# Optimization experiments

Measured on AMD Instinct MI355X. Metric: run time of the kernel, lower is better.

## Reference

```python
"""Hybrid autoregressive decoder trunk with DEPTH layers. Each layer applies, in order:
  1. macaron half-step SwiGLU FFN (residual weight 1/2)
  2. parallel head-group token mixing: one combined input projection whose columns are split among
     a short gated causal convolution group, an HGRN2 gated linear recurrence group (chunkwise form),
     and an RWKV-7 time-mixing group; the group outputs are concatenated and passed through one output projection
  3. cross-attention (4 heads) into a fixed set of MEM_LEN memory tokens
  4. macaron half-step SwiGLU FFN (residual weight 1/2)
Every sub-layer is pre-normalised with RMSNorm and a final RMSNorm is applied at the end.
Inputs: x (BATCH, SEQ, D_MODEL), mem (BATCH, MEM_LEN, D_MODEL), per-layer parameters stacked on a leading DEPTH axis.
Output: (BATCH, SEQ, D_MODEL).
"""
import jax
import jax.numpy as jnp
from jax import lax

D_MODEL = 1024
BATCH = 8
SEQ = 4096
DEPTH = 4

MEM_LEN = 256
D_FF = 2816
FFN_RES = 0.5
EPS = 1e-6
MIX_W = D_MODEL
CONV_W = D_MODEL // 4
CONV_LEN = 3
HG_HEAD_DIM = 64
HG_W = 3 * D_MODEL // 8
HG_HEADS = HG_W // HG_HEAD_DIM
HG_EXP_CLIP = 80.0
RW_HEAD_DIM = 64
RW_W = MIX_W - CONV_W - HG_W
RW_HEADS = RW_W // RW_HEAD_DIM
RW_DECAY_RANK = 64
RW_A_RANK = 64
RW_G_RANK = 128
RW_PROJ = 3 * RW_W + RW_DECAY_RANK + RW_A_RANK + RW_G_RANK
RW_SPLITS = (RW_W, 2 * RW_W, 3 * RW_W, 3 * RW_W + RW_DECAY_RANK, 3 * RW_W + RW_DECAY_RANK + RW_A_RANK)
RW_DECAY_SCALE = 0.606531
RW_GN_EPS = 64e-5
CONV_PROJ = 3 * CONV_W
HG_PROJ = 4 * HG_W
IN_W = CONV_PROJ + HG_PROJ + RW_PROJ
CHUNK = 64
XA_HEADS = 4
XA_HEAD_DIM = D_MODEL // XA_HEADS


def rmsnorm(x, g):
    xf = x.astype(jnp.float32)
    xf = xf * lax.rsqrt(jnp.mean(xf * xf, axis=-1, keepdims=True) + EPS)
    return (xf * g.astype(jnp.float32)).astype(x.dtype)


def swiglu_ffn(x, w_in, w_out):
    gate, up = jnp.split(x @ w_in, 2, axis=-1)
    return (jax.nn.silu(gate) * up) @ w_out


def short_conv_mixer(p, conv_w, conv_b):
    b_gate, c_gate, x_in = jnp.split(p, 3, axis=-1)
    z = c_gate * x_in
    zc = lax.conv_general_dilated(
        z, conv_w[:, None, :], window_strides=(1,), padding=[(CONV_LEN - 1, 0)],
        dimension_numbers=('NWC', 'WIO', 'NWC'), feature_group_count=CONV_W)
    return b_gate * (zc + conv_b)


def hgrn2_mixer(p, lb, norm_g):
    bsz, seqlen, _ = p.shape
    n_chunks = seqlen // CHUNK
    f32 = jnp.float32
    q, f_logit, i_in, g = jnp.split(p.astype(f32), 4, axis=-1)
    log_f = jax.nn.log_sigmoid(f_logit) + jnp.log1p(lb * jnp.exp(jnp.minimum(-f_logit, HG_EXP_CLIP)))
    k = (1.0 - lb) * jax.nn.sigmoid(-f_logit)
    q = jax.nn.silu(q)

    def to_chunks(t):
        return t.reshape(bsz, n_chunks, CHUNK, HG_HEADS, -1).transpose(1, 0, 3, 2, 4)

    causal = jnp.tril(jnp.ones((CHUNK, CHUNK), dtype=bool))[:, :, None]

    def chunk_step(state, inp):
        qc, kc, vc, lfc = inp
        b = jnp.cumsum(lfc, axis=2)
        o_inter = jnp.einsum('bhtd,bhde->bhte', qc * jnp.exp(b), state)
        diff = b[:, :, :, None, :] - b[:, :, None, :, :]
        dec = jnp.where(causal, jnp.exp(jnp.minimum(diff, 0.0)), 0.0)
        att = jnp.einsum('bhtd,bhsd,bhtsd->bhts', qc, kc, dec)
        o = o_inter + jnp.einsum('bhts,bhse->bhte', att, vc)
        b_last = b[:, :, -1:, :]
        state = (jnp.exp(b_last[:, :, 0, :])[..., None] * state
                 + jnp.einsum('bhsd,bhse->bhde', kc * jnp.exp(b_last - b), vc))
        return state, o

    state0 = jnp.zeros((bsz, HG_HEADS, HG_HEAD_DIM, HG_HEAD_DIM), f32)
    _, o = lax.scan(chunk_step, state0,
                    (to_chunks(q), to_chunks(k), to_chunks(i_in), to_chunks(log_f)))
    o = o.transpose(1, 0, 3, 2, 4).reshape(bsz, seqlen, HG_HEADS, HG_HEAD_DIM)
    o = o * lax.rsqrt(jnp.mean(o * o, axis=-1, keepdims=True) + EPS)
    o = o.reshape(bsz, seqlen, HG_W) * norm_g.astype(f32) * jax.nn.silu(g)
    return o.astype(p.dtype)


def rwkv7_mixer(p, mu, w0, w2, a0, a2, g2, k_k, k_a, r_k, ln_w, ln_b):
    bsz, seqlen, _ = p.shape
    f32 = jnp.float32
    cast = lambda t: t.astype(f32)
    pf = cast(p)
    p_prev = jnp.pad(pf, ((0, 0), (1, 0), (0, 0)))[:, :-1]
    pf = pf + (p_prev - pf) * cast(mu)
    r, k, v, wd, ad, gd = jnp.split(pf, RW_SPLITS, axis=-1)
    log_w = -RW_DECAY_SCALE * jax.nn.sigmoid(cast(w0) + jnp.tanh(wd) @ cast(w2))
    a = jax.nn.sigmoid(cast(a0) + ad @ cast(a2))
    g = jax.nn.sigmoid(gd) @ cast(g2)
    heads = lambda t: t.reshape(bsz, seqlen, RW_HEADS, RW_HEAD_DIM)
    kk = heads(k * cast(k_k))
    kk = kk / jnp.maximum(jnp.sqrt(jnp.sum(kk * kk, axis=-1, keepdims=True)), 1e-12)
    k = k * (1.0 + (a - 1.0) * cast(k_a))
    rh, kh, vh = heads(r), heads(k), heads(v)
    a_vec = -kk
    b_vec = kk * heads(a)
    tm = lambda t: jnp.swapaxes(t, 0, 1)

    def step(state, inp):
        r_t, w_t, k_t, v_t, a_t, b_t = inp
        sa = jnp.einsum('bhij,bhj->bhi', state, a_t)
        state = (state * w_t[:, :, None, :] + sa[..., None] * b_t[:, :, None, :]
                 + v_t[..., None] * k_t[:, :, None, :])
        return state, jnp.einsum('bhij,bhj->bhi', state, r_t)

    state0 = jnp.zeros((bsz, RW_HEADS, RW_HEAD_DIM, RW_HEAD_DIM), f32)
    _, y = lax.scan(step, state0, (tm(rh), tm(heads(jnp.exp(log_w))), tm(kh), tm(vh), tm(a_vec), tm(b_vec)))
    y = jnp.swapaxes(y, 0, 1)
    mean = jnp.mean(y, axis=-1, keepdims=True)
    var = jnp.mean(jnp.square(y - mean), axis=-1, keepdims=True)
    y = ((y - mean) * lax.rsqrt(var + RW_GN_EPS)).reshape(bsz, seqlen, RW_W) * cast(ln_w) + cast(ln_b)
    bonus = jnp.sum(rh * kh * cast(r_k), axis=-1, keepdims=True) * vh
    out = (y + bonus.reshape(bsz, seqlen, RW_W)) * g
    return out.astype(p.dtype)


def memory_cross_attention(h_n, mem_n, wq, wkv, wo):
    bsz, seqlen, _ = h_n.shape
    q = (h_n @ wq).reshape(bsz, seqlen, XA_HEADS, XA_HEAD_DIM)
    mk, mv = jnp.split(mem_n @ wkv, 2, axis=-1)
    mk = mk.reshape(bsz, -1, XA_HEADS, XA_HEAD_DIM)
    mv = mv.reshape(bsz, -1, XA_HEADS, XA_HEAD_DIM)
    s = jnp.einsum('bshd,bmhd->bhsm', q, mk).astype(jnp.float32) * (XA_HEAD_DIM ** -0.5)
    pr = jax.nn.softmax(s, axis=-1).astype(mv.dtype)
    o = jnp.einsum('bhsm,bmhd->bshd', pr, mv).reshape(bsz, seqlen, D_MODEL)
    return o @ wo


def setup_inputs(seed: int = 0) -> dict:
    key = jax.random.key(seed)
    ks = iter(jax.random.split(key, 40))
    nrm = lambda shape, scale: jax.random.normal(next(ks), shape, jnp.float32) * scale
    gain = lambda shape: 1.0 + nrm(shape, 0.02)
    L, D = DEPTH, D_MODEL
    return {
        'x': nrm((BATCH, SEQ, D), 1.0),
        'mem': nrm((BATCH, MEM_LEN, D), 1.0),
        'ffn1_norm': gain((L, D)),
        'ffn1_w_in': nrm((L, D, 2 * D_FF), D ** -0.5),
        'ffn1_w_out': nrm((L, D_FF, D), D_FF ** -0.5),
        'mix_norm': gain((L, D)),
        'w_mix_in': nrm((L, D, IN_W), D ** -0.5),
        'w_mix_out': nrm((L, MIX_W, D), MIX_W ** -0.5),
        'conv_w': nrm((L, CONV_LEN, CONV_W), CONV_LEN ** -0.5),
        'conv_b': nrm((L, CONV_W), 0.02),
        'hgrn_lb_logits': nrm((L, HG_W), 0.1),
        'hgrn_norm': gain((L, HG_W)),
        'rwkv_mu': jax.random.uniform(next(ks), (L, RW_PROJ), jnp.float32),
        'rwkv_w0': nrm((L, RW_W), 0.5),
        'rwkv_w2': nrm((L, RW_DECAY_RANK, RW_W), RW_DECAY_RANK ** -0.5),
        'rwkv_a0': nrm((L, RW_W), 0.1),
        'rwkv_a2': nrm((L, RW_A_RANK, RW_W), RW_A_RANK ** -0.5),
        'rwkv_g2': nrm((L, RW_G_RANK, RW_W), RW_G_RANK ** -0.5),
        'rwkv_k_k': 0.85 + nrm((L, RW_W), 0.05),
        'rwkv_k_a': 1.0 + nrm((L, RW_W), 0.05),
        'rwkv_r_k': nrm((L, RW_HEADS, RW_HEAD_DIM), 0.1),
        'rwkv_ln_w': gain((L, RW_W)),
        'rwkv_ln_b': nrm((L, RW_W), 0.02),
        'xattn_norm': gain((L, D)),
        'mem_norm': gain((L, D)),
        'xattn_wq': nrm((L, D, D), D ** -0.5),
        'xattn_wkv': nrm((L, D, 2 * D), D ** -0.5),
        'xattn_wo': nrm((L, D, D), D ** -0.5),
        'ffn2_norm': gain((L, D)),
        'ffn2_w_in': nrm((L, D, 2 * D_FF), D ** -0.5),
        'ffn2_w_out': nrm((L, D_FF, D), D_FF ** -0.5),
        'final_norm': gain((D,)),
    }


def reference(x, mem, ffn1_norm, ffn1_w_in, ffn1_w_out, mix_norm, w_mix_in, w_mix_out,
              conv_w, conv_b, hgrn_lb_logits, hgrn_norm, rwkv_mu, rwkv_w0, rwkv_w2, rwkv_a0,
              rwkv_a2, rwkv_g2, rwkv_k_k, rwkv_k_a, rwkv_r_k, rwkv_ln_w, rwkv_ln_b,
              xattn_norm, mem_norm, xattn_wq, xattn_wkv, xattn_wo,
              ffn2_norm, ffn2_w_in, ffn2_w_out, final_norm):
    lb_sm = jax.nn.softmax(hgrn_lb_logits.astype(jnp.float32), axis=0)
    lb_all = jnp.maximum(jnp.cumsum(lb_sm, axis=0) - lb_sm[0], 0.0)
    h = x
    for l in range(DEPTH):
        h = h + FFN_RES * swiglu_ffn(rmsnorm(h, ffn1_norm[l]), ffn1_w_in[l], ffn1_w_out[l])
        u = rmsnorm(h, mix_norm[l])
        p = u @ w_mix_in[l]
        p_conv, p_hg, p_rw = jnp.split(p, (CONV_PROJ, CONV_PROJ + HG_PROJ), axis=-1)
        y = jnp.concatenate([
            short_conv_mixer(p_conv, conv_w[l], conv_b[l]),
            hgrn2_mixer(p_hg, lb_all[l], hgrn_norm[l]),
            rwkv7_mixer(p_rw, rwkv_mu[l], rwkv_w0[l], rwkv_w2[l], rwkv_a0[l], rwkv_a2[l],
                        rwkv_g2[l], rwkv_k_k[l], rwkv_k_a[l], rwkv_r_k[l], rwkv_ln_w[l], rwkv_ln_b[l]),
        ], axis=-1)
        h = h + y @ w_mix_out[l]
        h = h + memory_cross_attention(rmsnorm(h, xattn_norm[l]), rmsnorm(mem, mem_norm[l]),
                                       xattn_wq[l], xattn_wkv[l], xattn_wo[l])
        h = h + FFN_RES * swiglu_ffn(rmsnorm(h, ffn2_norm[l]), ffn2_w_in[l], ffn2_w_out[l])
    return rmsnorm(h, final_norm)
```

## Files before the change

kernel.hip:

```cpp
#include <hip/hip_runtime.h>
#include <hip/hip_cooperative_groups.h>
#include <cstdio>
namespace cg = cooperative_groups;

#ifndef MK_PER_PHASE_LAUNCH
#define MK_PER_PHASE_LAUNCH 0
#endif

#ifndef DUP_K
#define DUP_K -1
#endif
#ifndef DUP_SYNC
#define DUP_SYNC 0
#endif
#define LAS __attribute__((address_space(3)))
typedef unsigned short bf16_t;
typedef short bf16x8 __attribute__((ext_vector_type(8)));
typedef float f32x4 __attribute__((ext_vector_type(4)));
typedef float f32x2 __attribute__((ext_vector_type(2)));
typedef unsigned u32x4 __attribute__((ext_vector_type(4)));
typedef unsigned u32x2 __attribute__((ext_vector_type(2)));

constexpr int T = 32768, D = 1024, SEQ = 4096, DFF = 2816, NL = 4;
constexpr int MT = 2048;
// ... 490 lines not shown
            asm volatile("s_waitcnt vmcnt(0)" ::: "memory");
        } else {
            XB_SPIN(xb_ld(&bar[XB_XGEN(b.x)]) == gen, bar);
            __builtin_amdgcn_fence(__ATOMIC_ACQUIRE, "agent");
            asm volatile("s_waitcnt vmcnt(0)" ::: "memory");
        }
    }
    __syncthreads();
}

struct Args { const float* in[32]; float* out; unsigned char* ws; int ph_lo, ph_hi; };
enum { I_X = 0, I_MEM, I_F1N, I_F1IN, I_F1OUT, I_MIXN, I_MIXIN, I_MIXOUT, I_CONVW, I_CONVB, I_LB, I_HGN, I_MU, I_W0, I_W2, I_A0, I_A2, I_G2, I_KK, I_KA, I_RK, I_LNW, I_LNB,
       I_XAN, I_MEMN, I_WQ, I_WKV, I_WO, I_F2N, I_F2IN, I_F2OUT, I_FINN };

__device__ __forceinline__ void transpose_item(const float* W, int N, int k0, int n0, const float* gain, float scale, bf16_t* WT, int ldk, int drow0, LAS float* scr, int lane) {
#pragma unroll
    for (int i = 0; i < 32; ++i) { const int kk = 2 * i + (lane >> 5); const float gk = gain ? gain[k0 + kk] * scale : scale;
        scr[kk * 33 + (lane & 31)] = W[(size_t)(k0 + kk) * N + n0 + (lane & 31)] * gk; }
    asm volatile("s_waitcnt lgkmcnt(0)" ::: "memory");
    const int c = lane & 7;
#pragma unroll
    for (int j = 0; j < 4; ++j) { const int n = (lane >> 3) + 8 * j; const LAS float* s = scr + (8 * c) * 33 + n;
        u32x4 o; o.x = pk2(s[0 * 33], s[1 * 33]); o.y = pk2(s[2 * 33], s[3 * 33]); o.z = pk2(s[4 * 33], s[5 * 33]); o.w = pk2(s[6 * 33], s[7 * 33]);
        *(u32x4*)(WT + (size_t)(drow0 + n) * ldk + k0 + 8 * c) = o; }
    asm volatile("s_waitcnt lgkmcnt(0)" ::: "memory");
}
__device__ __forceinline__ void conv_matrix_item(const float* W, int K, int N, const float* gain, float scale, bf16_t* WT, int mode, int item, LAS float* scr, int lane) {
    const int nblk = N / 32, kb = item / nblk, nb = item % nblk, k0 = 64 * kb, n0 = 32 * nb;
    int drow0 = n0;
    if (mode == 1) { const int up = n0 >= DFF, j0 = up ? n0 - DFF : n0; drow0 = 256 * (j0 / 128) + (j0 % 128) + (up ? 128 : 0); }
    transpose_item(W, N, k0, n0, gain, scale, WT, K, drow0, scr, lane);
}

__device__ __forceinline__ unsigned char* wbuf(const Args& a, int l) { return (l & 1) ? (unsigned char*)a.out + ((size_t)64 << 20) : a.ws; }
__device__ __forceinline__ void phase_convert_layer(const Args& a, LAS unsigned char* lds, int l, int first, int nblk) {
    const int tid = opaque_tid(), lane = tid & 63, wave = tid >> 6;
    LAS float* scr = (LAS float*)(lds + wave * 16384);
    const int gw = ((int)blockIdx.x - first) * 8 + wave, NGW = nblk * 8;
    unsigned char* ws = wbuf(a, l);
    constexpr int I_FIN = 16 * 176, I_FOUT = 44 * 32, I_MIN = 16 * 116, I_SQ = 16 * 32;
    constexpr int NITEMS = 2 * I_FIN + 2 * I_FOUT + I_MIN + 2 * I_SQ;
    for (int it = gw; it < NITEMS; it += NGW) {
        int r = it;
        if (r < I_FIN) { conv_matrix_item(a.in[I_F1IN] + (size_t)l * D * 2 * DFF, D, 2 * DFF, a.in[I_F1N] + l * D, 1.0f, (bf16_t*)(ws + W_FFN1_IN), 1, r, scr, lane); continue; } r -= I_FIN;
        if (r < I_FIN) { conv_matrix_item(a.in[I_F2IN] + (size_t)l * D * 2 * DFF, D, 2 * DFF, a.in[I_F2N] + l * D, 1.0f, (bf16_t*)(ws + W_FFN2_IN), 1, r, scr, lane); continue; } r -= I_FIN;
        if (r < I_FOUT) { conv_matrix_item(a.in[I_F1OUT] + (size_t)l * DFF * D, DFF, D, nullptr, 1.0f, (bf16_t*)(ws + W_FFN1_OUT), 0, r, scr, lane); continue; } r -= I_FOUT;
        if (r < I_FOUT) { conv_matrix_item(a.in[I_F2OUT] + (size_t)l * DFF * D, DFF, D, nullptr, 1.0f, (bf16_t*)(ws + W_FFN2_OUT), 0, r, scr, lane); continue; } r -= I_FOUT;
        if (r < I_MIN) { conv_matrix_item(a.in[I_MIXIN] + (size_t)l * D * INW, D, INW, a.in[I_MIXN] + l * D, 1.0f, (bf16_t*)(ws + W_MIX_IN), 0, r, scr, lane); continue; } r -= I_MIN;
        if (r < I_SQ) { conv_matrix_item(a.in[I_MIXOUT] + (size_t)l * D * D, D, D, nullptr, 1.0f, (bf16_t*)(ws + W_MIX_OUT), 0, r, scr, lane); continue; } r -= I_SQ;
        conv_matrix_item(a.in[I_WO] + (size_t)l * D * D, D, D, nullptr, 1.0f, (bf16_t*)(ws + W_O), 0, r, scr, lane);
    }
    {
        const float* wq = a.in[I_WQ] + (size_t)l * D * D; const float* gq = a.in[I_XAN] + l * D; bf16_t* wqn = (bf16_t*)(ws + W_Q);
        for (int idx = ((int)blockIdx.x - first) * 512 + tid; idx < D * D / 4; idx += nblk * 512) {
            const f32x4 v = *((const f32x4*)wq + idx) * (gq[idx >> 8] * 0.0625f);
            u32x2 w; w.x = pk2(v.x, v.y); w.y = pk2(v.z, v.w);
            *((u32x2*)wqn + idx) = w;
        }
    }
    bf16_t* lr = (bf16_t*)(ws + W_LR);
    const float* w2 = a.in[I_W2] + (size_t)l * 64 * 384; const float* a2 = a.in[I_A2] + (size_t)l * 64 * 384; const float* g2 = a.in[I_G2] + (size_t)l * 128 * 384;
    for (int idx = ((int)blockIdx.x - first) * 512 + tid; idx < LRWP * 256; idx += nblk * 512) {
        const int n = idx >> 8, k = idx & 255; float v = 0.f;
        if (n < 384) { if (k < 64) v = w2[k * 384 + n]; }
        else if (n < 768) { if (k >= 64 && k < 128) v = a2[(k - 64) * 384 + (n - 384)]; }
        else if (n < 1152) { if (k >= 128) v = g2[(k - 128) * 384 + (n - 768)]; }
        lr[idx] = (bf16_t)f2bf(v);
    }
}

__device__ __forceinline__ float lb_value(const float* lbl, int l, int c) {
    const float z0 = lbl[c], z1 = lbl[384 + c], z2 = lbl[768 + c], z3 = lbl[1152 + c];
    const float m = fmaxf(fmaxf(z0, z1), fmaxf(z2, z3));
    const float e0 = expf(z0 - m), e1 = expf(z1 - m), e2 = expf(z2 - m), e3 = expf(z3 - m);
    const float inv = 1.0f / ((e0 + e1) + (e2 + e3));
    float cs = 0.f;
    if (l >= 1) cs += e1 * inv;
    if (l >= 2) cs += e2 * inv;
    if (l >= 3) cs += e3 * inv;
    return fmaxf(cs, 0.f);
}
__device__ __forceinline__ void phase_setup(const Args& a, LAS unsigned char* lds) {
    const int tid = opaque_tid(), lane = tid & 63, wave = tid >> 6;
    const int gw = blockIdx.x * 8 + wave, NGW = gridDim.x * 8;
    unsigned char* ws = a.ws;
    bf16_t* hb = (bf16_t*)(ws + WS_HB); float* ssq = (float*)(ws + WS_SSQ);
    for (int row = gw; row < T; row += 2 * NGW) {
        const int row2 = (row + NGW < T) ? row + NGW : row;
        const f32x4* xr = (const f32x4*)(a.in[I_X] + (size_t)row * D) + lane;
        const f32x4* xr2 = (const f32x4*)(a.in[I_X] + (size_t)row2 * D) + lane;
        f32x4 v[4], v2[4];
#pragma unroll
        for (int j = 0; j < 4; ++j) { v[j] = xr[64 * j]; v2[j] = xr2[64 * j]; }
        u32x2* hbr = (u32x2*)(hb + (size_t)row * D) + lane;
        u32x2* hbr2 = (u32x2*)(hb + (size_t)row2 * D) + lane;
        float s = 0.f, s2 = 0.f;
#pragma unroll
        for (int j = 0; j < 4; ++j) {
            s += (v[j].x * v[j].x + v[j].y * v[j].y) + (v[j].z * v[j].z + v[j].w * v[j].w);
            s2 += (v2[j].x * v2[j].x + v2[j].y * v2[j].y) + (v2[j].z * v2[j].z + v2[j].w * v2[j].w);
            u32x2 w; w.x = pk2(v[j].x, v[j].y); w.y = pk2(v[j].z, v[j].w); hbr[64 * j] = w;
            u32x2 w2; w2.x = pk2(v2[j].x, v2[j].y); w2.y = pk2(v2[j].z, v2[j].w); hbr2[64 * j] = w2;
        }
        s = wave_sum(s); s2 = wave_sum(s2);
        if (lane < 4) { ssq[(size_t)row * 4 + lane] = (lane == 0) ? s : 0.f; ssq[(size_t)row2 * 4 + lane] = (lane == 0) ? s2 : 0.f; }
    }
    bf16_t* memh = (bf16_t*)(ws + WS_S1 + S1_MEMH);
    for (int row = gw; row < MT; row += NGW) {
        const f32x4* xr = (const f32x4*)(a.in[I_MEM] + (size_t)row * D) + lane;
        u32x2* o = (u32x2*)(memh + (size_t)row * D) + lane;
        f32x4 v[4]; float s = 0.f;
#pragma unroll
        for (int j = 0; j < 4; ++j) { v[j] = xr[64 * j]; s += (v[j].x * v[j].x + v[j].y * v[j].y) + (v[j].z * v[j].z + v[j].w * v[j].w); }
        const float rs = rsqrtf(wave_sum(s) * (1.0f / 1024.0f) + EPS);
#pragma unroll
        for (int j = 0; j < 4; ++j) { u32x2 w; w.x = pk2(v[j].x * rs, v[j].y * rs); w.y = pk2(v[j].z * rs, v[j].w * rs); o[64 * j] = w; }
    }
    if (blockIdx.x == 0) for (int i = tid; i < NL * 384; i += 512) ((float*)(ws + WS_LB))[i] = lb_value(a.in[I_LB], i / 384, i % 384);
    phase_convert_layer(a, lds, 0, 0, (int)gridDim.x);
    LAS float* scr = (LAS float*)(lds + wave * 16384);
    bf16_t* wkvT = (bf16_t*)(ws + WS_S1 + S1_WKV);
    constexpr int I_KV = 16 * 64;
    for (int it = gw; it < NL * I_KV; it += NGW) {
        const int l = it / I_KV, r = it % I_KV;
        conv_matrix_item(a.in[I_WKV] + (size_t)l * D * 2048, D, 2048, a.in[I_MEMN] + l * D, 1.0f, wkvT + (size_t)l * 2048 * D, 0, r, scr, lane);
    }
}

__device__ __forceinline__ void phase_prep(const Args& a, int l) {
    const int tid = opaque_tid(), lane = tid & 63, wave = tid >> 6;
    const int gw = blockIdx.x * 8 + wave, NGW = gridDim.x * 8;
    const bf16_t* p = (const bf16_t*)(a.ws + WS_S1); bf16_t* lrin = (bf16_t*)(a.ws + WS_LRIN);
    const f32x4 mu = *(const f32x4*)(a.in[I_MU] + (size_t)l * 1408 + 1152 + 4 * lane);
    for (int tk = gw; tk < T; tk += NGW) {
        const bf16_t* src = p + (size_t)tk * INW + PC_RW + 1152 + 4 * lane;
        const u32x2 c = *(const u32x2*)src;
        u32x2 pv = (u32x2){0u, 0u};
        if ((tk & (SEQ - 1)) != 0) pv = *(const u32x2*)(src - INW);
        float x[4] = {bflo(c.x), bfhi(c.x), bflo(c.y), bfhi(c.y)};
        const float xp[4] = {bflo(pv.x), bfhi(pv.x), bflo(pv.y), bfhi(pv.y)};
#pragma unroll
        for (int j = 0; j < 4; ++j) { x[j] = x[j] + (xp[j] - x[j]) * mu[j];
            if (lane < 16) x[j] = tanh_f(x[j]); else if (lane >= 32) x[j] = sigm(x[j]); }
        u32x2 w; w.x = pk2(x[0], x[1]); w.y = pk2(x[2], x[3]);
        *(u32x2*)(lrin + (size_t)tk * 256 + 4 * lane) = w;
    }
}

constexpr int CH = 32;
#define LDS_BARRIER() do { asm volatile("s_waitcnt lgkmcnt(0)" ::: "memory"); __builtin_amdgcn_s_barrier(); asm volatile("" ::: "memory"); } while (0)
__device__ __forceinline__ void scan_unit(const Args& a, LAS unsigned char* lds, int l, int b, int h, int qt) {
    const int tid = opaque_tid(), tok = tid >> 4, q = tid & 15, rl = (tid & 255) >> 4;
    const bool is_rw = __builtin_amdgcn_readfirstlane(tid >> 8) == 0;
    LAS float* L = (LAS float*)lds;
    LAS float* RA = L; LAS float* RB = L + 2048; LAS float* RW = L + 4096; LAS float* RK = L + 6144; LAS float* RR = L + 8192; LAS float* RV = L + 10240;
    LAS float* HQ = L + 10752; LAS float* HF = L + 12800; LAS float* HK = L + 14848; LAS float* HV = L + 16896;
    LAS float* YR = L + 17408; LAS float* YH = L + 17920;
    const bf16_t* p = (const bf16_t*)(a.ws + WS_S1); const bf16_t* lr = (const bf16_t*)(a.ws + WS_LROUT); bf16_t* yraw = (bf16_t*)a.out;
    const float* mu = a.in[I_MU] + (size_t)l * 1408;
    const int c4 = h * 64 + 4 * q, cv = h * 64 + qt * 16 + q;
    const f32x4 mu_r = *(const f32x4*)(mu + c4), mu_k = *(const f32x4*)(mu + 384 + c4);
    const float mu_v = mu[768 + cv];
    const f32x4 kkp = *(const f32x4*)(a.in[I_KK] + l * 384 + c4), kap = *(const f32x4*)(a.in[I_KA] + l * 384 + c4);
    f32x2 S01 = (f32x2){0.f, 0.f}, S23 = (f32x2){0.f, 0.f};
    const bool up4 = __builtin_amdgcn_update_dpp(0, q, 0x124, 0xF, 0xF, true) == (q ^ 4);
    const size_t tb = (size_t)b * SEQ;
    u32x2 r_c, r_p, k_c, k_p, lw_c, a_c, q_c, z_c; bf16_t v_c, v_p, hv_c;
#define SC_LOAD(t0) do { const size_t tg = tb + (t0) + tok; const bf16_t* pr = p + tg * INW; \
        r_c = *(const u32x2*)(pr + PC_RW + c4); k_c = *(const u32x2*)(pr + PC_RW + 384 + c4); v_c = pr[PC_RW + 768 + cv]; \
        if ((t0) + tok != 0) { r_p = *(const u32x2*)(pr - INW + PC_RW + c4); k_p = *(const u32x2*)(pr - INW + PC_RW + 384 + c4); v_p = pr[PC_RW + 768 + cv - INW]; } \
        else { r_p = (u32x2){0u, 0u}; k_p = (u32x2){0u, 0u}; v_p = 0; } \
        lw_c = *(const u32x2*)(lr + tg * LRW + c4); a_c = *(const u32x2*)(lr + tg * LRW + 384 + c4); \
        q_c = *(const u32x2*)(pr + PC_HG + c4); z_c = *(const u32x2*)(pr + PC_HG + 384 + c4); hv_c = pr[PC_HG + 768 + cv]; } while (0)
    SC_LOAD(0);
    for (int c = 0; c < SEQ / CH; ++c) {
        {
            const float rc[4] = {bflo(r_c.x), bfhi(r_c.x), bflo(r_c.y), bfhi(r_c.y)}, rp[4] = {bflo(r_p.x), bfhi(r_p.x), bflo(r_p.y), bfhi(r_p.y)};
            const float kc[4] = {bflo(k_c.x), bfhi(k_c.x), bflo(k_c.y), bfhi(k_c.y)}, kp[4] = {bflo(k_p.x), bfhi(k_p.x), bflo(k_p.y), bfhi(k_p.y)};
            const float lw[4] = {bflo(lw_c.x), bfhi(lw_c.x), bflo(lw_c.y), bfhi(lw_c.y)}, av[4] = {bflo(a_c.x), bfhi(a_c.x), bflo(a_c.y), bfhi(a_c.y)};
            f32x4 rs, ks, kk, A, B, W, Kq;
            float n2 = 0.f;
#pragma unroll
            for (int j = 0; j < 4; ++j) { rs[j] = rc[j] + (rp[j] - rc[j]) * mu_r[j]; ks[j] = kc[j] + (kp[j] - kc[j]) * mu_k[j]; kk[j] = ks[j] * kkp[j]; n2 += kk[j] * kk[j]; }
            n2 = sum16(n2);
            const float inv = rsqrtf(fmaxf(n2, 1e-24f));
#pragma unroll
            for (int j = 0; j < 4; ++j) { const float kn = kk[j] * inv; A[j] = -kn; B[j] = kn * av[j]; W[j] = __expf(lw[j]); Kq[j] = ks[j] * (1.0f + (av[j] - 1.0f) * kap[j]); }
            *(LAS f32x4*)(RA + tok * 64 + 4 * q) = A; *(LAS f32x4*)(RB + tok * 64 + 4 * q) = B; *(LAS f32x4*)(RW + tok * 64 + 4 * q) = W;
            *(LAS f32x4*)(RK + tok * 64 + 4 * q) = Kq; *(LAS f32x4*)(RR + tok * 64 + 4 * q) = rs;
            const float v0 = __uint_as_float((unsigned)v_c << 16), vp0 = __uint_as_float((unsigned)v_p << 16);
            RV[tok * 16 + q] = v0 + (vp0 - v0) * mu_v;
        }
        {
            const f32x4 Q = (f32x4){bflo(q_c.x), bfhi(q_c.x), bflo(q_c.y), bfhi(q_c.y)}, Kx = (f32x4){bflo(z_c.x), bfhi(z_c.x), bflo(z_c.y), bfhi(z_c.y)};
            *(LAS f32x4*)(HQ + tok * 64 + 4 * q) = Q; *(LAS f32x4*)(HK + tok * 64 + 4 * q) = Kx;
            HV[tok * 16 + q] = __uint_as_float((unsigned)hv_c << 16);
        }
        LDS_BARRIER();
        if (c + 1 < SEQ / CH) SC_LOAD((c + 1) * CH);
        if (is_rw) {
            f32x4 A = *(const LAS f32x4*)(RA + 4 * q), B = *(const LAS f32x4*)(RB + 4 * q), W = *(const LAS f32x4*)(RW + 4 * q);
            f32x4 Kq = *(const LAS f32x4*)(RK + 4 * q), R = *(const LAS f32x4*)(RR + 4 * q);
            float v = RV[rl];
#pragma unroll 1
            for (int t0 = 0; t0 < CH; t0 += 16) {
                float yp[16];
#pragma unroll
                for (int i = 0; i < 16; ++i) {
                    const int tn = (t0 + i + 1) * 64 + 4 * q;
                    const f32x4 nA = *(const LAS f32x4*)(RA + tn), nB = *(const LAS f32x4*)(RB + tn), nW = *(const LAS f32x4*)(RW + tn);
                    const f32x4 nK = *(const LAS f32x4*)(RK + tn), nR = *(const LAS f32x4*)(RR + tn);
                    const float nv = RV[(t0 + i + 1) * 16 + rl];
                    __builtin_amdgcn_sched_barrier(0);
                    f32x2 d = S01 * A.xy; d = S23 * A.zw + d;
                    const float sa = sum16(d.x + d.y);
                    const f32x2 vv = (f32x2){v, v}, sv = (f32x2){sa, sa};
                    const f32x2 t01 = S01 * W.xy + vv * Kq.xy, t23 = S23 * W.zw + vv * Kq.zw;
                    S01 = sv * B.xy + t01; S23 = sv * B.zw + t23;
                    f32x2 e = S01 * R.xy; e = S23 * R.zw + e;
                    yp[i] = e.x + e.y;
                    A = nA; B = nB; W = nW; Kq = nK; R = nR; v = nv;
                }
                YR[(t0 + q) * 16 + rl] = reduce_scatter16(yp, q, up4);
            }
        } else {
            f32x4 Q = *(const LAS f32x4*)(HQ + 4 * q), Kx = *(const LAS f32x4*)(HK + 4 * q);
            float v = HV[rl];
#pragma unroll 1
            for (int t0 = 0; t0 < CH; t0 += 16) {
                float op[16];
#pragma unroll
                for (int i = 0; i < 16; ++i) {
                    const int tn = (t0 + i + 1) * 64 + 4 * q;
                    const f32x4 nQ = *(const LAS f32x4*)(HQ + tn), nK = *(const LAS f32x4*)(HK + tn);
                    const float nv = HV[(t0 + i + 1) * 16 + rl];
                    __builtin_amdgcn_sched_barrier(0);
                    const f32x2 vv = (f32x2){v, v};
                    S01 = Kx.xy * (vv - S01) + S01; S23 = Kx.zw * (vv - S23) + S23;
                    f32x2 e = S01 * Q.xy; e = S23 * Q.zw + e;
                    op[i] = e.x + e.y;
                    Q = nQ; Kx = nK; v = nv;
                }
                YH[(t0 + q) * 16 + rl] = reduce_scatter16(op, q, up4);
            }
        }
        LDS_BARRIER();
        {
            const int tk2 = (tid & 255) >> 3, pr2 = tid & 7;
            const f32x2 yy = *(const LAS f32x2*)((is_rw ? YR : YH) + tk2 * 16 + 2 * pr2);
            *(unsigned*)(yraw + (tb + (size_t)c * CH + tk2) * 768 + (is_rw ? 384 : 0) + h * 64 + qt * 16 + 2 * pr2) = pk2(yy.x, yy.y);
        }
    }
#undef SC_LOAD
    LDS_BARRIER();
}
__device__ __forceinline__ void phase_scan(const Args& a, LAS unsigned char* lds, int l) {
    for (int s = blockIdx.x; s < 192; s += gridDim.x) scan_unit(a, lds, l, s / 24, (s % 24) >> 2, s & 3);
    if (l + 1 < NL) {
        const int first = gridDim.x > 192 ? 192 : 0;
        if ((int)blockIdx.x >= first) phase_convert_layer(a, lds, l + 1, first, (int)gridDim.x - first);
    }
}

__device__ __forceinline__ f32x4 ld4bf(const bf16_t* p) { const u32x2 w = *(const u32x2*)p; return (f32x4){bflo(w.x), bfhi(w.x), bflo(w.y), bfhi(w.y)}; }
__device__ __forceinline__ void st4bf(bf16_t* p, f32x4 v) { u32x2 w; w.x = pk2(v.x, v.y); w.y = pk2(v.z, v.w); *(u32x2*)p = w; }
__device__ __forceinline__ f32x4 cvt4bf(u32x2 w) { return (f32x4){bflo(w.x), bfhi(w.x), bflo(w.y), bfhi(w.y)}; }
__device__ __forceinline__ void phase_post(const Args& a, int l) {
    const int tid = opaque_tid(), q = tid & 15, wave = __builtin_amdgcn_readfirstlane(tid >> 6), sub4 = (tid >> 4) & 3;
    const bf16_t* p = (const bf16_t*)(a.ws + WS_S1); const bf16_t* lr = (const bf16_t*)(a.ws + WS_LROUT); const bf16_t* yraw = (const bf16_t*)a.out;
    bf16_t* y = (bf16_t*)(a.ws + WS_YQ);
    const int it0 = blockIdx.x, nit = T / 2, dit = gridDim.x;
    const u32x2 Z = (u32x2){0u, 0u};
    if (wave < 2) {
        const int i = wave * 4 + sub4, sub = i >> 2, c = (i & 3) * 64 + 4 * q;
        const float* cw = a.in[I_CONVW] + (size_t)l * 768;
        const f32x4 w0 = *(const f32x4*)(cw + c), w1 = *(const f32x4*)(cw + 256 + c), w2 = *(const f32x4*)(cw + 512 + c), cb = *(const f32x4*)(a.in[I_CONVB] + l * 256 + c);
        u32x2 bg, c0, x0, c1, x1, c2, x2;
#define CV_LOAD(it) do { const int tk = 2 * (it) + sub, t = tk & (SEQ - 1); const bf16_t* pr = p + (size_t)tk * INW + c; \
            bg = *(const u32x2*)pr; c0 = *(const u32x2*)(pr + 256); x0 = *(const u32x2*)(pr + 512); \
            if (t >= 1) { c1 = *(const u32x2*)(pr - INW + 256); x1 = *(const u32x2*)(pr - INW + 512); } else { c1 = Z; x1 = Z; } \
            if (t >= 2) { c2 = *(const u32x2*)(pr - 2 * INW + 256); x2 = *(const u32x2*)(pr - 2 * INW + 512); } else { c2 = Z; x2 = Z; } } while (0)
        CV_LOAD(it0);
        for (int it = it0; it < nit; it += dit) {
            const f32x4 fb = cvt4bf(bg), z0 = cvt4bf(c0) * cvt4bf(x0), z1 = cvt4bf(c1) * cvt4bf(x1), z2 = cvt4bf(c2) * cvt4bf(x2);
            if (it + dit < nit) CV_LOAD(it + dit);
            st4bf(y + (size_t)(2 * it + sub) * D + c, fb * ((w0 * z2 + w1 * z1 + w2 * z0) + cb));
        }
#undef CV_LOAD
    } else if (wave < 5) {
        const int i = (wave - 2) * 4 + sub4, sub = i >= 6 ? 1 : 0, c = (i - 6 * sub) * 64 + 4 * q;
        const f32x4 hn = *(const f32x4*)(a.in[I_HGN] + l * 384 + c);
        u32x2 ro, rg;
#define HG_LOAD(it) do { const int tk = 2 * (it) + sub; ro = *(const u32x2*)(yraw + (size_t)tk * 768 + c); rg = *(const u32x2*)(p + (size_t)tk * INW + PC_HG + 1152 + c); } while (0)
        HG_LOAD(it0);
        for (int it = it0; it < nit; it += dit) {
            const f32x4 o = cvt4bf(ro), g = cvt4bf(rg);
            if (it + dit < nit) HG_LOAD(it + dit);
            const float ms = sum16((o.x * o.x + o.y * o.y) + (o.z * o.z + o.w * o.w)) * (1.0f / 64.0f);
            const float rs = rsqrtf(ms + EPS);
            st4bf(y + (size_t)(2 * it + sub) * D + 256 + c, o * rs * hn * g);
        }
#undef HG_LOAD
    } else {
        const int i = (wave - 5) * 4 + sub4, sub = i >= 6 ? 1 : 0, c = (i - 6 * sub) * 64 + 4 * q;
        const float* mu = a.in[I_MU] + (size_t)l * 1408;
        const f32x4 mur = *(const f32x4*)(mu + c), muk = *(const f32x4*)(mu + 384 + c), muv = *(const f32x4*)(mu + 768 + c);
        const f32x4 ka = *(const f32x4*)(a.in[I_KA] + l * 384 + c), rk = *(const f32x4*)(a.in[I_RK] + l * 384 + c);
        const f32x4 lnw = *(const f32x4*)(a.in[I_LNW] + l * 384 + c), lnb = *(const f32x4*)(a.in[I_LNB] + l * 384 + c);
        u32x2 ry, rr, rrp, rkk, rkp, rv, rvp, ra, rg;
#define RW_LOAD(it) do { const int tk = 2 * (it) + sub, t = tk & (SEQ - 1); const bf16_t* pr = p + (size_t)tk * INW + PC_RW + c; \
            ry = *(const u32x2*)(yraw + (size_t)tk * 768 + 384 + c); rr = *(const u32x2*)pr; rkk = *(const u32x2*)(pr + 384); rv = *(const u32x2*)(pr + 768); \
            if (t >= 1) { rrp = *(const u32x2*)(pr - INW); rkp = *(const u32x2*)(pr - INW + 384); rvp = *(const u32x2*)(pr - INW + 768); } else { rrp = Z; rkp = Z; rvp = Z; } \
            ra = *(const u32x2*)(lr + (size_t)tk * LRW + 384 + c); rg = *(const u32x2*)(lr + (size_t)tk * LRW + 768 + c); } while (0)
        RW_LOAD(it0);
        for (int it = it0; it < nit; it += dit) {
            const f32x4 yv = cvt4bf(ry), av = cvt4bf(ra), g = cvt4bf(rg);
            f32x4 r = cvt4bf(rr), k = cvt4bf(rkk), v = cvt4bf(rv);
            r = r + (cvt4bf(rrp) - r) * mur; k = k + (cvt4bf(rkp) - k) * muk; v = v + (cvt4bf(rvp) - v) * muv;
            if (it + dit < nit) RW_LOAD(it + dit);
            float s1 = (yv.x + yv.y) + (yv.z + yv.w), bs = 0.f;
#pragma unroll
            for (int jj = 0; jj < 4; ++jj) bs += r[jj] * (k[jj] * (1.0f + (av[jj] - 1.0f) * ka[jj])) * rk[jj];
            sum16x2(s1, bs);
            const f32x4 d = yv - s1 * (1.0f / 64.0f);
            const float var = sum16((d.x * d.x + d.y * d.y) + (d.z * d.z + d.w * d.w)) * (1.0f / 64.0f);
            const float rs = rsqrtf(var + 64e-5f);
            st4bf(y + (size_t)(2 * it + sub) * D + 640 + c, ((d * rs * lnw + lnb) + v * bs) * g);
        }
#undef RW_LOAD
    }
}

__device__ __forceinline__ void phase_final(const Args& a) {
    const int tid = opaque_tid(), lane = tid & 63, wave = tid >> 6;
    const int gw = blockIdx.x * 8 + wave, NGW = gridDim.x * 8;
    const bf16_t* hb = (const bf16_t*)(a.ws + WS_HB);
    const f32x4* gn = (const f32x4*)(a.in[I_FINN]) + lane;
    const f32x4 g0 = gn[0], g1 = gn[64], g2 = gn[128], g3 = gn[192];
    for (int row = gw; row < T; row += 2 * NGW) {
        const int row2 = (row + NGW < T) ? row + NGW : row;
        const u32x2* hr = (const u32x2*)(hb + (size_t)row * D) + lane;
        const u32x2* hr2 = (const u32x2*)(hb + (size_t)row2 * D) + lane;
        u32x2 w[4], w2[4];
#pragma unroll
        for (int j = 0; j < 4; ++j) { w[j] = hr[64 * j]; w2[j] = hr2[64 * j]; }
        f32x4 v[4], v2[4]; float s = 0.f, s2 = 0.f;
#pragma unroll
        for (int j = 0; j < 4; ++j) {
            v[j] = (f32x4){bflo(w[j].x), bfhi(w[j].x), bflo(w[j].y), bfhi(w[j].y)}; v2[j] = (f32x4){bflo(w2[j].x), bfhi(w2[j].x), bflo(w2[j].y), bfhi(w2[j].y)};
            s += (v[j].x * v[j].x + v[j].y * v[j].y) + (v[j].z * v[j].z + v[j].w * v[j].w);
            s2 += (v2[j].x * v2[j].x + v2[j].y * v2[j].y) + (v2[j].z * v2[j].z + v2[j].w * v2[j].w);
        }
        const float rs = rsqrtf(wave_sum(s) * (1.0f / 1024.0f) + EPS), rs2 = rsqrtf(wave_sum(s2) * (1.0f / 1024.0f) + EPS);
        f32x4* orow = (f32x4*)(a.out + (size_t)row * D) + lane;
        f32x4* orow2 = (f32x4*)(a.out + (size_t)row2 * D) + lane;
        orow[0] = v[0] * rs * g0; orow[64] = v[1] * rs * g1; orow[128] = v[2] * rs * g2; orow[192] = v[3] * rs * g3;
        orow2[0] = v2[0] * rs2 * g0; orow2[64] = v2[1] * rs2 * g1; orow2[128] = v2[2] * rs2 * g2; orow2[192] = v2[3] * rs2 * g3;
    }
}

#ifdef DIS_MISC
#define MISC(x) do {} while (0)
#else
#define MISC(x) x
#endif
enum { K_NONE = 0, K_BF16, K_SWIGLU, K_RESID, K_LOWRANK, K_SOFTMAX, K_MEMKV };
__global__ void __launch_bounds__(512) mk_fwd(Args a) {
    extern __shared__ __attribute__((aligned(16))) unsigned char lds_raw[];
    LAS unsigned char* lds = (LAS unsigned char*)lds_raw;
    cg::grid_group grid = cg::this_grid();
    unsigned char* ws = a.ws;
    float* ssq = (float*)(ws + WS_SSQ);
    bf16_t* hb = (bf16_t*)(ws + WS_HB);
    if (threadIdx.x < 2) ((volatile LAS unsigned*)(lds + LDS_MISC))[threadIdx.x] = 0u;
    __syncthreads();
    const XcdBarrier xbar = xcd_barrier_post((unsigned*)(ws + WS_CTL), (volatile LAS unsigned*)(lds + LDS_MISC));
    for (int ph = a.ph_lo; ph < a.ph_hi; ++ph) {
      const int kk = (ph >= 2 && ph < NPH - 1) ? (ph - 2) % 12 : -1;
      const int nrep = (kk == 5) ? 2 : ((DUP_K >= 0 && kk == DUP_K) ? 2 : 1);
      for (int rep = 0; rep < nrep; ++rep) {
        int kind = K_NONE;
        Gemm g; g.A = nullptr; g.Bt = nullptr; g.M = T; g.N = D; g.K = D; g.lda = D; g.ldb = D;
        g.aHi = 0xffffffffu; g.aLo = 0; g.aPn = 0; g.bPn = 0xffffffffu; g.bHi = 0; g.bLo = 0; g.aSh = 0; g.aMsk = 0; g.bSh = 0; g.bMsk = 0;
        bf16_t* o1 = nullptr; int ldc = D, ncols = D, emode = 0; const float* rs_ssq = nullptr; float alpha = 1.0f;
        int l = 0, sG = (int)gridDim.x, sC = (int)blockIdx.x;
#ifdef DIS_MISC
        if (ph == 0) { }
#else
        if (ph == 0) { phase_setup(a, lds); }
#endif
        else if (ph == 1) {
            kind = K_MEMKV; g.A = (const bf16_t*)(ws + WS_S1 + S1_MEMH); g.Bt = (const bf16_t*)(ws + WS_S1 + S1_WKV); g.M = MT; g.N = 8192;
#ifdef DIS_MISC
        } else if (ph == NPH - 1) { }
#else
        } else if (ph == NPH - 1) { phase_final(a); }
#endif
        else {
            l = (ph - 2) / 12; const int k = kk;
            const unsigned char* wb = wbuf(a, l);
            bf16_t* Mt = (bf16_t*)(ws + WS_LRIN);
            bf16_t* PWt = (bf16_t*)((unsigned char*)a.out + ((size_t)112 << 20));
            switch (k) {
            case 0: case 10: kind = K_SWIGLU; g.A = hb; g.Bt = (const bf16_t*)(wb + (k == 0 ? W_FFN1_IN : W_FFN2_IN)); g.N = 2 * DFF; o1 = (bf16_t*)(ws + WS_S1); break;
            case 1: case 11: kind = K_RESID; g.A = (const bf16_t*)(ws + WS_S1); g.Bt = (const bf16_t*)(wb + (k == 1 ? W_FFN1_OUT : W_FFN2_OUT)); g.K = DFF; g.lda = DFF; g.ldb = DFF; alpha = 0.5f; break;
            case 2: kind = K_BF16; g.A = hb; g.Bt = (const bf16_t*)(wb + W_MIX_IN); g.N = INWP; o1 = (bf16_t*)(ws + WS_S1); ldc = INW; ncols = INW; rs_ssq = ssq; emode = 1; break;
// ... 83 lines not shown
```

Baseline: 9.284 ms.

## Double-buffer scan chunk LDS staging to drop one barrier per chunk

The scan unit now keeps two LDS buffers. While the recurrence runs on chunk c, the next chunk's preprocessed operands are filled into the other buffer and the loads for chunk c+2 are issued. The writeout of chunk c-1 is deferred into the next iteration, so each chunk needs one barrier instead of two, and the fill work overlaps the serial scan. It also removes the unused HF region. The cost is double the LDS footprint (32K floats, 128KB), which may limit occupancy and could clash with other phases' LDS budgets.

Result: no change. 9.172 ms (median of 2 runs) (-1.2%).

```diff
diff --git a/kernel.hip b/kernel.hip
--- a/kernel.hip
+++ b/kernel.hip
@@ -666,10 +666,8 @@
 __device__ __forceinline__ void scan_unit(const Args& a, LAS unsigned char* lds, int l, int b, int h, int qt) {
     const int tid = opaque_tid(), tok = tid >> 4, q = tid & 15, rl = (tid & 255) >> 4;
     const bool is_rw = __builtin_amdgcn_readfirstlane(tid >> 8) == 0;
+    constexpr int oRA = 0, oRB = 2048, oRW = 4096, oRK = 6144, oRR = 8192, oRV = 10240, oHQ = 10752, oHK = 12800, oHV = 14848, oYR = 15360, oYH = 15872, BUFF = 16384;
     LAS float* L = (LAS float*)lds;
-    LAS float* RA = L; LAS float* RB = L + 2048; LAS float* RW = L + 4096; LAS float* RK = L + 6144; LAS float* RR = L + 8192; LAS float* RV = L + 10240;
-    LAS float* HQ = L + 10752; LAS float* HF = L + 12800; LAS float* HK = L + 14848; LAS float* HV = L + 16896;
-    LAS float* YR = L + 17408; LAS float* YH = L + 17920;
     const bf16_t* p = (const bf16_t*)(a.ws + WS_S1); const bf16_t* lr = (const bf16_t*)(a.ws + WS_LROUT); bf16_t* yraw = (bf16_t*)a.out;
     const float* mu = a.in[I_MU] + (size_t)l * 1408;
     const int c4 = h * 64 + 4 * q, cv = h * 64 + qt * 16 + q;
@@ -686,45 +684,48 @@
         else { r_p = (u32x2){0u, 0u}; k_p = (u32x2){0u, 0u}; v_p = 0; } \
         lw_c = *(const u32x2*)(lr + tg * LRW + c4); a_c = *(const u32x2*)(lr + tg * LRW + 384 + c4); \
         q_c = *(const u32x2*)(pr + PC_HG + c4); z_c = *(const u32x2*)(pr + PC_HG + 384 + c4); hv_c = pr[PC_HG + 768 + cv]; } while (0)
+#define SC_FILL(LB) do { \
+        const float rc[4] = {bflo(r_c.x), bfhi(r_c.x), bflo(r_c.y), bfhi(r_c.y)}, rp[4] = {bflo(r_p.x), bfhi(r_p.x), bflo(r_p.y), bfhi(r_p.y)}; \
+        const float kc[4] = {bflo(k_c.x), bfhi(k_c.x), bflo(k_c.y), bfhi(k_c.y)}, kp[4] = {bflo(k_p.x), bfhi(k_p.x), bflo(k_p.y), bfhi(k_p.y)}; \
+        const float lw[4] = {bflo(lw_c.x), bfhi(lw_c.x), bflo(lw_c.y), bfhi(lw_c.y)}, av[4] = {bflo(a_c.x), bfhi(a_c.x), bflo(a_c.y), bfhi(a_c.y)}; \
+        f32x4 rs, ks, kk, A, B, W, Kq; float n2 = 0.f; \
+        _Pragma("unroll") for (int j = 0; j < 4; ++j) { rs[j] = rc[j] + (rp[j] - rc[j]) * mu_r[j]; ks[j] = kc[j] + (kp[j] - kc[j]) * mu_k[j]; kk[j] = ks[j] * kkp[j]; n2 += kk[j] * kk[j]; } \
+        n2 = sum16(n2); \
+        const float inv = rsqrtf(fmaxf(n2, 1e-24f)); \
+        _Pragma("unroll") for (int j = 0; j < 4; ++j) { const float kn = kk[j] * inv; A[j] = -kn; B[j] = kn * av[j]; W[j] = __expf(lw[j]); Kq[j] = ks[j] * (1.0f + (av[j] - 1.0f) * kap[j]); } \
+        *(LAS f32x4*)((LB) + oRA + tok * 64 + 4 * q) = A; *(LAS f32x4*)((LB) + oRB + tok * 64 + 4 * q) = B; *(LAS f32x4*)((LB) + oRW + tok * 64 + 4 * q) = W; \
+        *(LAS f32x4*)((LB) + oRK + tok * 64 + 4 * q) = Kq; *(LAS f32x4*)((LB) + oRR + tok * 64 + 4 * q) = rs; \
+        const float v0 = __uint_as_float((unsigned)v_c << 16), vp0 = __uint_as_float((unsigned)v_p << 16); \
+        (LB)[oRV + tok * 16 + q] = v0 + (vp0 - v0) * mu_v; \
+        const f32x4 Q = (f32x4){bflo(q_c.x), bfhi(q_c.x), bflo(q_c.y), bfhi(q_c.y)}, Kx = (f32x4){bflo(z_c.x), bfhi(z_c.x), bflo(z_c.y), bfhi(z_c.y)}; \
+        *(LAS f32x4*)((LB) + oHQ + tok * 64 + 4 * q) = Q; *(LAS f32x4*)((LB) + oHK + tok * 64 + 4 * q) = Kx; \
+        (LB)[oHV + tok * 16 + q] = __uint_as_float((unsigned)hv_c << 16); } while (0)
+#define SC_WRITEOUT(cc) do { const LAS float* YB = L + ((cc) & 1) * BUFF; const int tk2 = (tid & 255) >> 3, pr2 = tid & 7; \
+        const f32x2 yy = *(const LAS f32x2*)(YB + (is_rw ? oYR : oYH) + tk2 * 16 + 2 * pr2); \
+        *(unsigned*)(yraw + (tb + (size_t)(cc) * CH + tk2) * 768 + (is_rw ? 384 : 0) + h * 64 + qt * 16 + 2 * pr2) = pk2(yy.x, yy.y); } while (0)
+    constexpr int NCH = SEQ / CH;
     SC_LOAD(0);
-    for (int c = 0; c < SEQ / CH; ++c) {
-        {
-            const float rc[4] = {bflo(r_c.x), bfhi(r_c.x), bflo(r_c.y), bfhi(r_c.y)}, rp[4] = {bflo(r_p.x), bfhi(r_p.x), bflo(r_p.y), bfhi(r_p.y)};
-            const float kc[4] = {bflo(k_c.x), bfhi(k_c.x), bflo(k_c.y), bfhi(k_c.y)}, kp[4] = {bflo(k_p.x), bfhi(k_p.x), bflo(k_p.y), bfhi(k_p.y)};
-            const float lw[4] = {bflo(lw_c.x), bfhi(lw_c.x), bflo(lw_c.y), bfhi(lw_c.y)}, av[4] = {bflo(a_c.x), bfhi(a_c.x), bflo(a_c.y), bfhi(a_c.y)};
-            f32x4 rs, ks, kk, A, B, W, Kq;
-            float n2 = 0.f;
-#pragma unroll
-            for (int j = 0; j < 4; ++j) { rs[j] = rc[j] + (rp[j] - rc[j]) * mu_r[j]; ks[j] = kc[j] + (kp[j] - kc[j]) * mu_k[j]; kk[j] = ks[j] * kkp[j]; n2 += kk[j] * kk[j]; }
-            n2 = sum16(n2);
-            const float inv = rsqrtf(fmaxf(n2, 1e-24f));
-#pragma unroll
-            for (int j = 0; j < 4; ++j) { const float kn = kk[j] * inv; A[j] = -kn; B[j] = kn * av[j]; W[j] = __expf(lw[j]); Kq[j] = ks[j] * (1.0f + (av[j] - 1.0f) * kap[j]); }
-            *(LAS f32x4*)(RA + tok * 64 + 4 * q) = A; *(LAS f32x4*)(RB + tok * 64 + 4 * q) = B; *(LAS f32x4*)(RW + tok * 64 + 4 * q) = W;
-            *(LAS f32x4*)(RK + tok * 64 + 4 * q) = Kq; *(LAS f32x4*)(RR + tok * 64 + 4 * q) = rs;
-            const float v0 = __uint_as_float((unsigned)v_c << 16), vp0 = __uint_as_float((unsigned)v_p << 16);
-            RV[tok * 16 + q] = v0 + (vp0 - v0) * mu_v;
-        }
-        {
-            const f32x4 Q = (f32x4){bflo(q_c.x), bfhi(q_c.x), bflo(q_c.y), bfhi(q_c.y)}, Kx = (f32x4){bflo(z_c.x), bfhi(z_c.x), bflo(z_c.y), bfhi(z_c.y)};
-            *(LAS f32x4*)(HQ + tok * 64 + 4 * q) = Q; *(LAS f32x4*)(HK + tok * 64 + 4 * q) = Kx;
-            HV[tok * 16 + q] = __uint_as_float((unsigned)hv_c << 16);
-        }
-        LDS_BARRIER();
-        if (c + 1 < SEQ / CH) SC_LOAD((c + 1) * CH);
+    SC_FILL(L);
+    SC_LOAD(CH);
+    LDS_BARRIER();
+    for (int c = 0; c < NCH; ++c) {
+        LAS float* SB = L + (c & 1) * BUFF;
+        if (c > 0) SC_WRITEOUT(c - 1);
+        if (c + 1 < NCH) { LAS float* NB = L + ((c + 1) & 1) * BUFF; SC_FILL(NB); if (c + 2 < NCH) SC_LOAD((c + 2) * CH); }
         if (is_rw) {
-            f32x4 A = *(const LAS f32x4*)(RA + 4 * q), B = *(const LAS f32x4*)(RB + 4 * q), W = *(const LAS f32x4*)(RW + 4 * q);
-            f32x4 Kq = *(const LAS f32x4*)(RK + 4 * q), R = *(const LAS f32x4*)(RR + 4 * q);
-            float v = RV[rl];
+            const LAS float* RA = SB + oRA + 4 * q; const LAS float* RV = SB + oRV + rl;
+            f32x4 A = *(const LAS f32x4*)(RA), B = *(const LAS f32x4*)(RA + oRB), W = *(const LAS f32x4*)(RA + oRW);
+            f32x4 Kq = *(const LAS f32x4*)(RA + oRK), R = *(const LAS f32x4*)(RA + oRR);
+            float v = RV[0];
 #pragma unroll 1
             for (int t0 = 0; t0 < CH; t0 += 16) {
                 float yp[16];
 #pragma unroll
                 for (int i = 0; i < 16; ++i) {
-                    const int tn = (t0 + i + 1) * 64 + 4 * q;
-                    const f32x4 nA = *(const LAS f32x4*)(RA + tn), nB = *(const LAS f32x4*)(RB + tn), nW = *(const LAS f32x4*)(RW + tn);
-                    const f32x4 nK = *(const LAS f32x4*)(RK + tn), nR = *(const LAS f32x4*)(RR + tn);
-                    const float nv = RV[(t0 + i + 1) * 16 + rl];
+                    const int tn = (t0 + i + 1) * 64;
+                    const f32x4 nA = *(const LAS f32x4*)(RA + tn), nB = *(const LAS f32x4*)(RA + oRB + tn), nW = *(const LAS f32x4*)(RA + oRW + tn);
+                    const f32x4 nK = *(const LAS f32x4*)(RA + oRK + tn), nR = *(const LAS f32x4*)(RA + oRR + tn);
+                    const float nv = RV[(t0 + i + 1) * 16];
                     __builtin_amdgcn_sched_barrier(0);
                     f32x2 d = S01 * A.xy; d = S23 * A.zw + d;
                     const float sa = sum16(d.x + d.y);
@@ -735,19 +736,20 @@
                     yp[i] = e.x + e.y;
                     A = nA; B = nB; W = nW; Kq = nK; R = nR; v = nv;
                 }
-                YR[(t0 + q) * 16 + rl] = reduce_scatter16(yp, q, up4);
+                SB[oYR + (t0 + q) * 16 + rl] = reduce_scatter16(yp, q, up4);
             }
         } else {
-            f32x4 Q = *(const LAS f32x4*)(HQ + 4 * q), Kx = *(const LAS f32x4*)(HK + 4 * q);
-            float v = HV[rl];
+            const LAS float* HQ = SB + oHQ + 4 * q; const LAS float* HV = SB + oHV + rl;
+            f32x4 Q = *(const LAS f32x4*)(HQ), Kx = *(const LAS f32x4*)(HQ + (oHK - oHQ));
+            float v = HV[0];
 #pragma unroll 1
             for (int t0 = 0; t0 < CH; t0 += 16) {
                 float op[16];
 #pragma unroll
                 for (int i = 0; i < 16; ++i) {
-                    const int tn = (t0 + i + 1) * 64 + 4 * q;
-                    const f32x4 nQ = *(const LAS f32x4*)(HQ + tn), nK = *(const LAS f32x4*)(HK + tn);
-                    const float nv = HV[(t0 + i + 1) * 16 + rl];
+                    const int tn = (t0 + i + 1) * 64;
+                    const f32x4 nQ = *(const LAS f32x4*)(HQ + tn), nK = *(const LAS f32x4*)(HQ + (oHK - oHQ) + tn);
+                    const float nv = HV[(t0 + i + 1) * 16];
                     __builtin_amdgcn_sched_barrier(0);
                     const f32x2 vv = (f32x2){v, v};
                     S01 = Kx.xy * (vv - S01) + S01; S23 = Kx.zw * (vv - S23) + S23;
@@ -755,17 +757,15 @@
                     op[i] = e.x + e.y;
                     Q = nQ; Kx = nK; v = nv;
                 }
-                YH[(t0 + q) * 16 + rl] = reduce_scatter16(op, q, up4);
+                SB[oYH + (t0 + q) * 16 + rl] = reduce_scatter16(op, q, up4);
             }
         }
         LDS_BARRIER();
-        {
-            const int tk2 = (tid & 255) >> 3, pr2 = tid & 7;
-            const f32x2 yy = *(const LAS f32x2*)((is_rw ? YR : YH) + tk2 * 16 + 2 * pr2);
-            *(unsigned*)(yraw + (tb + (size_t)c * CH + tk2) * 768 + (is_rw ? 384 : 0) + h * 64 + qt * 16 + 2 * pr2) = pk2(yy.x, yy.y);
-        }
-    }
+    }
+    SC_WRITEOUT(NCH - 1);
 #undef SC_LOAD
+#undef SC_FILL
+#undef SC_WRITEOUT
     LDS_BARRIER();
 }
 __device__ __forceinline__ void phase_scan(const Args& a, LAS unsigned char* lds, int l) {
```
